# Performance work log

Hardware: AMD Instinct MI355X
Metric: run time of the kernel (lower is better)

The kernel has to match this reference:

```python
"""One inference step (DEPTH=2 layers) of a hybrid causal decoder trunk, run for a prompt group and a sample group with shared weights.

Layer i uses token mixer (i mod 2): layer 0 = multi-scale causal pooling mixer (PoolFormer style), layer 1 = multi-scale retention (RetNet, chunkwise-recurrent form). Every layer: x += mixer(rmsnorm(x)); x += convffn(rmsnorm(x)); x += sigmoid(rmsnorm(x) @ Wg) * (p[i] @ Wp). Final RMSNorm.

Inputs:
  x_prompt (BATCH, SEQ, D_MODEL), x_sample (DEC_BATCH, DEC_SEQ, D_MODEL)
  p_prompt (DEPTH, BATCH, SEQ, PLE_DIM), p_sample (DEPTH, DEC_BATCH, DEC_SEQ, PLE_DIM)
  state_pool (N_POOL_LAYERS, DEC_BATCH, POOL_BUF, D_MODEL): last 15 normalised mixer-input rows
  state_ret (N_RET_LAYERS, DEC_BATCH, RET_HEADS, RET_DK, RET_DV): retention recurrent state
  state_conv (DEPTH, DEC_BATCH, CONV_W-1, 2*FFN_DIM): last 2 up-projected ConvFFN rows
Output tuple:
  (y_prompt (BATCH, SEQ, D_MODEL), y_sample (DEC_BATCH, DEC_SEQ, D_MODEL),
   new_pool_prompt (N_POOL_LAYERS, BATCH, POOL_BUF, D_MODEL), new_pool_sample (N_POOL_LAYERS, DEC_BATCH, POOL_BUF, D_MODEL),
   new_ret_prompt (N_RET_LAYERS, BATCH, RET_HEADS, RET_DK, RET_DV), new_ret_sample (N_RET_LAYERS, DEC_BATCH, RET_HEADS, RET_DK, RET_DV),
   new_conv_prompt (DEPTH, BATCH, CONV_W-1, 2*FFN_DIM), new_conv_sample (DEPTH, DEC_BATCH, CONV_W-1, 2*FFN_DIM))
"""
import jax, jax.numpy as jnp
from jax import lax

D_MODEL = 2048
BATCH = 4
SEQ = 2048
DEPTH = 2
DEC_BATCH = 128
DEC_SEQ = 4
PAST_LEN = 16384

N_MIXERS = 2
N_POOL_LAYERS = (DEPTH + 1) // 2
N_RET_LAYERS = DEPTH // 2
POOL_WINDOWS = (2, 4, 8, 16)
POOL_GROUPS = len(POOL_WINDOWS)
POOL_GW = D_MODEL // POOL_GROUPS
POOL_BUF = max(POOL_WINDOWS) - 1
RET_HEADS = 8
RET_DK = D_MODEL // RET_HEADS
RET_DV = 2 * RET_DK
RET_QK = RET_HEADS * RET_DK
RET_V = RET_HEADS * RET_DV
RET_CHUNK = 128
ROPE_BASE = 10000.0
FFN_DIM = 5632
CONV_W = 3
PLE_DIM = 256
EPS = 1e-6


F32 = jnp.float32


def _rmsnorm(x, g):
    xf = x.astype(F32)
    y = xf * lax.rsqrt(jnp.mean(xf * xf, axis=-1, keepdims=True) + EPS)
    return (y * g.astype(F32)).astype(x.dtype)


def _pool_mixer(h, buf, pos0, w, scale):
    B, T, D = h.shape
    h_ext = jnp.concatenate([buf.astype(h.dtype), h], axis=1)
    cs = jnp.cumsum(h_ext.astype(F32), axis=1)
    cs = jnp.concatenate([jnp.zeros((B, 1, D), F32), cs], axis=1)
    pos = pos0 + jnp.arange(T)
    P = POOL_BUF
    outs = []
    for gi, win in enumerate(POOL_WINDOWS):
        sl = slice(gi * POOL_GW, (gi + 1) * POOL_GW)
        hi = cs[:, P + 1:P + 1 + T, sl]
        lo = cs[:, P + 1 - win:P + 1 - win + T, sl]
        cnt = jnp.minimum(pos + 1, win).astype(F32)[None, :, None]
        d = (hi - lo) / cnt - h[..., sl].astype(F32)
        outs.append(jnp.einsum('btc,cd->btd', d.astype(h.dtype), w[gi]))
    y = jnp.concatenate(outs, axis=-1) * scale
    return y, h_ext[:, -P:]


def _rotary(x, pos):
    half = RET_DK // 2
    inv = ROPE_BASE ** (-jnp.arange(half, dtype=F32) / half)
    ang = pos.astype(F32)[:, None] * inv[None, :]
    cos, sin = jnp.cos(ang), jnp.sin(ang)
    x1, x2 = x[..., :half], x[..., half:]
    return jnp.concatenate([x1 * cos - x2 * sin, x1 * sin + x2 * cos], axis=-1)


def _retention_decays(C):
    log_g = jnp.log1p(-(2.0 ** (-5.0 - jnp.arange(RET_HEADS, dtype=F32))))
    n = jnp.arange(C, dtype=F32)
    diff = n[:, None] - n[None, :]
    intra = jnp.where(diff >= 0, jnp.exp(log_g[:, None, None] * jnp.maximum(diff, 0.0)), 0.0)
    cross = jnp.exp(log_g[:, None] * (n + 1.0))
    kdec = jnp.exp(log_g[:, None] * (C - 1.0 - n))
    sdec = jnp.exp(log_g * C)
    return intra, cross, kdec, sdec


def _retention(h, s0, pos0, w_in, w_out):
    B, T, _ = h.shape
    proj = jnp.einsum('btd,de->bte', h, w_in)
    q = proj[..., :RET_QK]
    k = proj[..., RET_QK:2 * RET_QK]
    v = proj[..., 2 * RET_QK:2 * RET_QK + RET_V]
    g = proj[..., 2 * RET_QK + RET_V:]

    def heads(t, dh):
        return t.reshape(B, T, RET_HEADS, dh).transpose(0, 2, 1, 3).astype(F32)

    pos = pos0 + jnp.arange(T)
    q = _rotary(heads(q, RET_DK), pos)
    k = _rotary(heads(k, RET_DK), pos) * (RET_DK ** -0.5)
    v = heads(v, RET_DV)
    C = RET_CHUNK if T % RET_CHUNK == 0 else T
    nc = T // C
    intra, cross, kdec, sdec = _retention_decays(C)

    def to_chunks(t):
        return jnp.moveaxis(t.reshape(B, RET_HEADS, nc, C, t.shape[-1]), 2, 0)

    def step(S, qkv):
        qc, kc, vc = qkv
        sc = jnp.einsum('bhnk,bhmk->bhnm', qc, kc) * intra
        o = (jnp.einsum('bhnm,bhmv->bhnv', sc, vc)
             + jnp.einsum('bhnk,bhkv->bhnv', qc, S) * cross[None, :, :, None])
        S = sdec[None, :, None, None] * S + jnp.einsum('bhmk,bhmv->bhkv', kc * kdec[None, :, :, None], vc)
        return S, o

    s_new, o = lax.scan(step, s0.astype(F32), (to_chunks(q), to_chunks(k), to_chunks(v)))
    o = jnp.moveaxis(o, 0, 2).reshape(B, RET_HEADS, T, RET_DV)
    mu = jnp.mean(o, axis=-1, keepdims=True)
    var = jnp.mean(jnp.square(o - mu), axis=-1, keepdims=True)
    o = (o - mu) * lax.rsqrt(var + EPS)
    o = o.transpose(0, 2, 1, 3).reshape(B, T, RET_V)
    y = jnp.einsum('btv,vd->btd', (jax.nn.silu(g.astype(F32)) * o).astype(h.dtype), w_out)
    return y, s_new


def _conv_ffn(h, buf, w_up, cw, cb, w_down):
    T = h.shape[1]
    u = jnp.einsum('btd,df->btf', h, w_up)
    u_ext = jnp.concatenate([buf.astype(u.dtype), u], axis=1)
    c = cw[0] * u_ext[:, :T] + cw[1] * u_ext[:, 1:T + 1] + cw[2] * u_ext[:, 2:T + 2] + cb
    gate, up = c[..., :FFN_DIM], c[..., FFN_DIM:]
    y = jnp.einsum('btf,fd->btd', jax.nn.silu(gate) * up, w_down)
    return y, u_ext[:, -(CONV_W - 1):]


def _trunk(x, p, pool_bufs, ret_states, conv_bufs, pos0, norm_mix, norm_ffn, norm_ple, norm_final,
           pool_w, pool_scale, ret_w_in, ret_w_out, ffn_w_up, ffn_conv_w, ffn_conv_b, ffn_w_down,
           ple_w_proj, ple_w_gate):
    new_pool, new_ret, new_conv = [], [], []
    for i in range(DEPTH):
        h = _rmsnorm(x, norm_mix[i])
        j = i // N_MIXERS
        if i % N_MIXERS == 0:
            y, nb = _pool_mixer(h, pool_bufs[j], pos0, pool_w[j], pool_scale[j])
            new_pool.append(nb)
        else:
            y, ns = _retention(h, ret_states[j], pos0, ret_w_in[j], ret_w_out[j])
            new_ret.append(ns)
        x = x + y
        h = _rmsnorm(x, norm_ffn[i])
        y, nc = _conv_ffn(h, conv_bufs[i], ffn_w_up[i], ffn_conv_w[i], ffn_conv_b[i], ffn_w_down[i])
        new_conv.append(nc)
        x = x + y
        gate = jax.nn.sigmoid(jnp.einsum('btd,de->bte', _rmsnorm(x, norm_ple[i]), ple_w_gate[i]).astype(F32))
        emb = jnp.einsum('btp,pd->btd', p[i].astype(x.dtype), ple_w_proj[i])
        x = x + (gate * emb.astype(F32)).astype(x.dtype)
    return _rmsnorm(x, norm_final), jnp.stack(new_pool), jnp.stack(new_ret), jnp.stack(new_conv)


def setup_inputs(seed: int = 0) -> dict:
    key = jax.random.key(seed)
    ks = jax.random.split(key, 24)
    nrm = jax.random.normal
    F2 = 2 * FFN_DIM
    return {
        "x_prompt": nrm(ks[0], (BATCH, SEQ, D_MODEL), F32),
        "x_sample": nrm(ks[1], (DEC_BATCH, DEC_SEQ, D_MODEL), F32),
        "p_prompt": nrm(ks[2], (DEPTH, BATCH, SEQ, PLE_DIM), F32),
        "p_sample": nrm(ks[3], (DEPTH, DEC_BATCH, DEC_SEQ, PLE_DIM), F32),
        "state_pool": nrm(ks[4], (N_POOL_LAYERS, DEC_BATCH, POOL_BUF, D_MODEL), F32),
        "state_ret": 0.1 * nrm(ks[5], (N_RET_LAYERS, DEC_BATCH, RET_HEADS, RET_DK, RET_DV), F32),
        "state_conv": nrm(ks[6], (DEPTH, DEC_BATCH, CONV_W - 1, F2), F32),
        "norm_mix": 1.0 + 0.02 * nrm(ks[7], (DEPTH, D_MODEL), F32),
        "norm_ffn": 1.0 + 0.02 * nrm(ks[8], (DEPTH, D_MODEL), F32),
        "norm_ple": 1.0 + 0.02 * nrm(ks[9], (DEPTH, D_MODEL), F32),
        "norm_final": 1.0 + 0.02 * nrm(ks[10], (D_MODEL,), F32),
        "pool_w": nrm(ks[11], (N_POOL_LAYERS, POOL_GROUPS, POOL_GW, POOL_GW), F32) * POOL_GW ** -0.5,
        "pool_scale": 0.5 + 0.05 * nrm(ks[12], (N_POOL_LAYERS, D_MODEL), F32),
        "ret_w_in": nrm(ks[13], (N_RET_LAYERS, D_MODEL, 2 * RET_QK + 2 * RET_V), F32) * D_MODEL ** -0.5,
        "ret_w_out": nrm(ks[14], (N_RET_LAYERS, RET_V, D_MODEL), F32) * RET_V ** -0.5,
        "ffn_w_up": nrm(ks[15], (DEPTH, D_MODEL, F2), F32) * D_MODEL ** -0.5,
        "ffn_conv_w": 0.5 * nrm(ks[16], (DEPTH, CONV_W, F2), F32),
        "ffn_conv_b": 0.01 * nrm(ks[17], (DEPTH, F2), F32),
        "ffn_w_down": nrm(ks[18], (DEPTH, FFN_DIM, D_MODEL), F32) * FFN_DIM ** -0.5,
        "ple_w_proj": nrm(ks[19], (DEPTH, PLE_DIM, D_MODEL), F32) * PLE_DIM ** -0.5,
        "ple_w_gate": nrm(ks[20], (DEPTH, D_MODEL, D_MODEL), F32) * D_MODEL ** -0.5,
    }


def reference(x_prompt, x_sample, p_prompt, p_sample, state_pool, state_ret, state_conv,
              norm_mix, norm_ffn, norm_ple, norm_final, pool_w, pool_scale, ret_w_in, ret_w_out,
              ffn_w_up, ffn_conv_w, ffn_conv_b, ffn_w_down, ple_w_proj, ple_w_gate):
    dt = x_prompt.dtype
    zero_pool = jnp.zeros((N_POOL_LAYERS, BATCH, POOL_BUF, D_MODEL), dt)
    zero_ret = jnp.zeros((N_RET_LAYERS, BATCH, RET_HEADS, RET_DK, RET_DV), F32)
    zero_conv = jnp.zeros((DEPTH, BATCH, CONV_W - 1, 2 * FFN_DIM), dt)
    y_prompt, pool_p, ret_p, conv_p = _trunk(
        x_prompt, p_prompt, zero_pool, zero_ret, zero_conv, 0,
        norm_mix, norm_ffn, norm_ple, norm_final, pool_w, pool_scale, ret_w_in, ret_w_out,
        ffn_w_up, ffn_conv_w, ffn_conv_b, ffn_w_down, ple_w_proj, ple_w_gate)
    y_sample, pool_s, ret_s, conv_s = _trunk(
        x_sample, p_sample, state_pool, state_ret, state_conv, PAST_LEN,
        norm_mix, norm_ffn, norm_ple, norm_final, pool_w, pool_scale, ret_w_in, ret_w_out,
        ffn_w_up, ffn_conv_w, ffn_conv_b, ffn_w_down, ple_w_proj, ple_w_gate)
    return (y_prompt, y_sample, pool_p, pool_s, ret_p, ret_s, conv_p, conv_s)
```

## Files before the change

kernel.hip:

```cpp
#include <hip/hip_runtime.h>
#include <cstdio>
#include <cstdint>

#ifndef MK_ONE_LAUNCH
#define MK_ONE_LAUNCH 1
#endif

#ifndef PROBE_DUP
#define PROBE_DUP 0
#endif
#define REP(k) _Pragma("unroll") for (int rep_ = 0; rep_ < 1 + ((PROBE_DUP >> (k)) & 1); ++rep_)
#define LAS __attribute__((address_space(3)))
#define GAS __attribute__((address_space(1)))
typedef unsigned short bf16;
typedef short bf16x8 __attribute__((ext_vector_type(8)));
typedef short s16x4 __attribute__((ext_vector_type(4)));
typedef float f32x4 __attribute__((ext_vector_type(4)));
typedef float f32x2 __attribute__((ext_vector_type(2)));
typedef unsigned u32x4 __attribute__((ext_vector_type(4)));
typedef unsigned u32x2 __attribute__((ext_vector_type(2)));
typedef GAS unsigned gu32;

constexpr int D = 2048, NB = 4, SEQ = 2048, DB = 128, DS = 4;
constexpr int MP = NB * SEQ, MS = DB * DS, M = MP + MS;
// ... 294 lines not shown

struct EpiUp {
    static constexpr bool RSTD = true; static constexpr int PRE = 0, PB = 1;
    bf16* U; const float* ssq_in; float* convP; float* convS;
    template <int NV> __device__ __forceinline__ void seg(int row, int cseg, int pn, const f32x4* v0, const f32x4* v1, float rs, bool smp, const f32x4*) const {
        float* cbase = smp ? convS : convP;
        int crow = -1;
        if (!smp) { const int t = row & (SEQ - 1); if (t >= SEQ - 2) crow = (row >> 11) * 2 + (t - (SEQ - 2)); }
        else { const int s_ = row - MP, t = s_ & 3; if (t >= 2) crow = (s_ >> 2) * 2 + (t - 2); }
        const unsigned ub = (unsigned)(row * F2 + pn * BM + cseg) * 2u;
#pragma unroll
        for (int bj = 0; bj < 2; ++bj) { const f32x4* v = bj ? v1 : v0; f32x4 r[NV];
#pragma unroll
            for (int n = 0; n < NV; ++n) r[n] = v[n] * rs;
            stg(U, ub + bj * HALF * 2, PackT<NV>::pack(r));
            if (crow >= 0) {
#pragma unroll
                for (int n = 0; n < NV; ++n) stg(cbase, (unsigned)(crow * F2 + bj * FF + pn * HALF + cseg + 4 * n) * 4u, r[n]); } }
    }
};

struct EpiPle {
    static constexpr bool RSTD = true; static constexpr int PRE = 4, PB = 4;
    const bf16* xbin; const bf16* emb; const float* ssq_in; bf16* xb; float* ssq_out;
    template <int NV> __device__ __forceinline__ void pre(int row, int cseg, int pn, bool, f32x4* buf) const {
        const unsigned oe = (unsigned)(row * D + pn * BM + cseg);
#pragma unroll
        for (int bj = 0; bj < 2; ++bj) {
            if (NV == 2) { buf[bj] = __builtin_bit_cast(f32x4, ldg<u32x4>(xbin, (oe + bj * HALF) * 2u)); buf[2 + bj] = __builtin_bit_cast(f32x4, ldg<u32x4>(emb, (oe + bj * HALF) * 2u)); }
            else { const u32x2 x2 = ldg<u32x2>(xbin, (oe + bj * HALF) * 2u), e2 = ldg<u32x2>(emb, (oe + bj * HALF) * 2u);
                buf[bj] = __builtin_bit_cast(f32x4, (u32x4){x2.x, x2.y, 0u, 0u}); buf[2 + bj] = __builtin_bit_cast(f32x4, (u32x4){e2.x, e2.y, 0u, 0u}); } }
    }
    template <int NV> __device__ __forceinline__ void seg(int row, int cseg, int pn, const f32x4* v0, const f32x4* v1, float rs, bool, const f32x4* buf) const {
        const unsigned oe = (unsigned)(row * D + pn * BM + cseg);
        float ss = 0.f;
#pragma unroll
        for (int bj = 0; bj < 2; ++bj) { const f32x4* v = bj ? v1 : v0; f32x4 r[NV], e[2], x[2];
            const u32x4 xw = __builtin_bit_cast(u32x4, buf[bj]), ew = __builtin_bit_cast(u32x4, buf[2 + bj]);
            x[0] = (f32x4){bflo(xw.x), bfhi(xw.x), bflo(xw.y), bfhi(xw.y)}; x[1] = (f32x4){bflo(xw.z), bfhi(xw.z), bflo(xw.w), bfhi(xw.w)};
            e[0] = (f32x4){bflo(ew.x), bfhi(ew.x), bflo(ew.y), bfhi(ew.y)}; e[1] = (f32x4){bflo(ew.z), bfhi(ew.z), bflo(ew.w), bfhi(ew.w)};
#pragma unroll
            for (int n = 0; n < NV; ++n) { const f32x4 a = v[n] * rs;
#pragma unroll
                for (int k = 0; k < 4; ++k) r[n][k] = x[n][k] + sigmoid_f(a[k]) * e[n][k]; }
            stg(xb, (oe + bj * HALF) * 2u, PackT<NV>::pack(r)); ss += sumsq<NV>(r); }
        ss += __shfl_xor(ss, 16); ss += __shfl_xor(ss, 32);
        if ((__builtin_amdgcn_mbcnt_hi(~0u, __builtin_amdgcn_mbcnt_lo(~0u, 0u)) >> 4) == 0u) unsafeAtomicAdd(ssq_out + row, ss);
    }
};

struct EpiPleFin {
    static constexpr bool FIN = true;
    const bf16* xin; const bf16* emb; const float* ssq_in; float* ssq_out; const float* gfin; float* out; unsigned* pcnt; unsigned* tmo;
    template <int NV> __device__ __forceinline__ float row(int row, int cseg, int pn, f32x4* v0, f32x4* v1, float rs) const {
        const unsigned oe = (unsigned)(row * D + pn * BM + cseg);
        f32x4 xb_[2][NV]; typename PackT<NV>::T eb[2], xw[2];
#pragma unroll
        for (int bj = 0; bj < 2; ++bj) { eb[bj] = ldg<typename PackT<NV>::T>(emb, (oe + bj * HALF) * 2u); xw[bj] = ldg<typename PackT<NV>::T>(xin, (oe + bj * HALF) * 2u); }
#pragma unroll
        for (int bj = 0; bj < 2; ++bj) PackT<NV>::unpack(xw[bj], xb_[bj]);
        float ss = 0.f;
#pragma unroll
        for (int bj = 0; bj < 2; ++bj) { f32x4* v = bj ? v1 : v0; f32x4 e[NV]; PackT<NV>::unpack(eb[bj], e);
#pragma unroll
            for (int n = 0; n < NV; ++n) { const f32x4 a = v[n] * rs; f32x4 r;
#pragma unroll
                for (int k = 0; k < 4; ++k) r[k] = xb_[bj][n][k] + sigmoid_f(a[k]) * e[n][k];
                v[n] = r; ss += (r[0] * r[0] + r[1] * r[1]) + (r[2] * r[2] + r[3] * r[3]); } }
        ss += __shfl_xor(ss, 16); ss += __shfl_xor(ss, 32);
        return ss;
    }
    __device__ __forceinline__ void tile(Acc& acc, const Unit& u, int wr, int wc, int fr, int fq) const {
        const int row0 = u.pm * BM + wr * 64 + fr, cseg = wc * 32 + 8 * fq;
        float rsv[2][4];
#pragma unroll
        for (int ai = 0; ai < 2; ++ai)
#pragma unroll
            for (int m = 0; m < 4; ++m) rsv[ai][m] = ldg<float>(ssq_in, (unsigned)(row0 + ai * HALF + m * 16) * 4u);
#pragma unroll
        for (int ai = 0; ai < 2; ++ai)
#pragma unroll
            for (int m = 0; m < 4; ++m) { const int r_ = row0 + ai * HALF + m * 16;
                const float ss = row<2>(r_, cseg, u.pn, acc[ai][0][m], acc[ai][1][m], __builtin_amdgcn_rsqf(rsv[ai][m] * (1.f / D) + EPS));
                if (fq == 0) unsafeAtomicAdd(ssq_out + r_, ss); }
    }
    __device__ __forceinline__ void strip(f32x4 (&accx)[2], const Unit& u, int wr, int wc, int fr, int fq) const {
        const int r_ = MP + 16 * u.pm + fr, cseg = wc * 32 + 8 * fq + 4 * wr;
        const float ss = row<1>(r_, cseg, u.pn, &accx[0], &accx[1], __builtin_amdgcn_rsqf(ldg<float>(ssq_in, (unsigned)r_ * 4u) * (1.f / D) + EPS));
        if (fq == 0) unsafeAtomicAdd(ssq_out + r_, ss);
    }
    __device__ __forceinline__ void finish(Acc& acc, f32x4 (&accx)[2], const Unit& u, int wr, int wc, int fr, int fq, int wid) const {
        asm volatile("s_waitcnt vmcnt(0)\n\ts_barrier" ::: "memory");
        if (wid == 0 && fr == 0 && fq == 0) {
            unsigned* c = pcnt + 64 * u.pm;
            __hip_atomic_fetch_add(c, 1u, __ATOMIC_RELAXED, __HIP_MEMORY_SCOPE_AGENT);
            unsigned sp = 0u;
            while (__hip_atomic_load(c, __ATOMIC_RELAXED, __HIP_MEMORY_SCOPE_AGENT) < 8u) { __builtin_amdgcn_s_sleep(1);
                if (++sp > (1u << 22)) { __hip_atomic_store(tmo, 0x900u | (unsigned)u.pm, __ATOMIC_RELAXED, __HIP_MEMORY_SCOPE_AGENT); break; } }
        }
        asm volatile("s_waitcnt vmcnt(0) lgkmcnt(0)\n\ts_barrier" ::: "memory");
        const int row0 = u.pm * BM + wr * 64 + fr, cseg = wc * 32 + 8 * fq;
        float sq[2][4];
#pragma unroll
        for (int ai = 0; ai < 2; ++ai)
#pragma unroll
            for (int m = 0; m < 4; ++m) sq[ai][m] = __builtin_bit_cast(float, __hip_atomic_load((const unsigned*)(ssq_out + row0 + ai * HALF + m * 16), __ATOMIC_RELAXED, __HIP_MEMORY_SCOPE_AGENT));
        const int rx = MP + 16 * u.pm + fr;
        const float sqx = __builtin_bit_cast(float, __hip_atomic_load((const unsigned*)(ssq_out + rx), __ATOMIC_RELAXED, __HIP_MEMORY_SCOPE_AGENT));
        f32x4 g4[2][2];
#pragma unroll
        for (int bj = 0; bj < 2; ++bj)
#pragma unroll
            for (int n = 0; n < 2; ++n) g4[bj][n] = ldg<f32x4>(gfin, (unsigned)(u.pn * BM + bj * HALF + cseg + 4 * n) * 4u);
#pragma unroll
        for (int ai = 0; ai < 2; ++ai)
#pragma unroll
            for (int m = 0; m < 4; ++m) { const float rs = __builtin_amdgcn_rsqf(sq[ai][m] * (1.f / D) + EPS); const unsigned oe = (unsigned)((row0 + ai * HALF + m * 16) * D + u.pn * BM + cseg);
#pragma unroll
                for (int bj = 0; bj < 2; ++bj)
#pragma unroll
                    for (int n = 0; n < 2; ++n) stg(out, (oe + bj * HALF + 4 * n) * 4u, acc[ai][bj][m][n] * rs * g4[bj][n]); }
        { const float rs = __builtin_amdgcn_rsqf(sqx * (1.f / D) + EPS); const unsigned oe = (unsigned)(rx * D + u.pn * BM + cseg + 4 * wr);
#pragma unroll
          for (int bj = 0; bj < 2; ++bj) stg(out, (oe + bj * HALF) * 4u, accx[bj] * rs * g4[bj][wr]); }
    }
};

struct EpiRetIn {
    static constexpr bool RSTD = true; static constexpr int PRE = 0, PB = 1;
    bf16* P; const float* ssq_in; const float* rope;
    template <int NV> __device__ __forceinline__ void seg(int row, int cseg, int pn, const f32x4* v0, const f32x4* v1, float rs, bool smp, const f32x4*) const {
        const int kind = pn < 8 ? 0 : (pn < 16 ? 1 : (pn < 32 ? 2 : 3));
        const unsigned pb = (unsigned)(row * NPROJ + pn * BM + cseg) * 2u;
        f32x4 o1[NV], o2[NV];
        if (kind <= 1) {
            const int pi = smp ? SEQ + ((row - MP) & 3) : (row & (SEQ - 1));
            float sc = rs;
            if (kind == 1) sc *= 0.0625f * (smp ? 1.f : __builtin_amdgcn_exp2f(-(float)((row & 127) + 1) * gamma_l2(pn - 8)));
#pragma unroll
            for (int n = 0; n < NV; ++n) { const f32x4 c = ldg<f32x4>(rope, (unsigned)(pi * 128 + cseg + 4 * n) * 4u), s_ = ldg<f32x4>(rope, (unsigned)((NPOS + pi) * 128 + cseg + 4 * n) * 4u);
                const f32x4 x1 = v0[n] * sc, x2 = v1[n] * sc;
                o1[n] = x1 * c - x2 * s_; o2[n] = x1 * s_ + x2 * c; }
        } else {
#pragma unroll
            for (int n = 0; n < NV; ++n) { o1[n] = v0[n] * rs; o2[n] = v1[n] * rs;
                if (kind == 3) {
#pragma unroll
                    for (int k = 0; k < 4; ++k) { o1[n][k] = silu_f(o1[n][k]); o2[n][k] = silu_f(o2[n][k]); } } }
        }
        stg(P, pb, PackT<NV>::pack(o1)); stg(P, pb + HALF * 2, PackT<NV>::pack(o2));
    }
};

#ifndef ROT_DPP
#define ROT_DPP 1
#endif
#if ROT_DPP
__device__ __forceinline__ float rot1(float x, int) { return __int_as_float(__builtin_amdgcn_update_dpp(0, __float_as_int(x), 0x121  , 0xf, 0xf, false)); }
#else
__device__ __forceinline__ float rot1(float x, int addr) { return __int_as_float(__builtin_amdgcn_ds_bpermute(addr, __float_as_int(x))); }
#endif
__device__ __forceinline__ f32x4 rot4(f32x4 v, int addr) { f32x4 r; r.x = rot1(v.x, addr); r.y = rot1(v.y, addr); r.z = rot1(v.z, addr); r.w = rot1(v.w, addr); return r; }
__device__ __forceinline__ f32x4 sel4(bool c, f32x4 a, f32x4 b) { return (f32x4){c ? a[0] : b[0], c ? a[1] : b[1], c ? a[2] : b[2], c ? a[3] : b[3]}; }
struct EpiUpAct {
    static constexpr bool FIN = false;
    bf16* ACT; const float* ssq_in; float* convP; float* convS; const float* cw; const float* cb; const float* sconv; float* ubnd; LAS float* xch;
    __device__ __forceinline__ void tile(Acc& acc, const Unit& u, int wr, int wc, int fr, int fq) const {
        const int row0 = u.pm * BM + wr * 64 + fr, cseg = wc * 32 + 8 * fq; const bool smp = u.pm >= MP / BM;
        { float rsv[2][4];
#pragma unroll
          for (int ai = 0; ai < 2; ++ai)
#pragma unroll
            for (int m = 0; m < 4; ++m) rsv[ai][m] = ldg<float>(ssq_in, (unsigned)(row0 + ai * HALF + m * 16) * 4u);
#pragma unroll
          for (int ai = 0; ai < 2; ++ai)
#pragma unroll
            for (int m = 0; m < 4; ++m) { const float rs = __builtin_amdgcn_rsqf(rsv[ai][m] * (1.f / D) + EPS);
#pragma unroll
                for (int bj = 0; bj < 2; ++bj)
#pragma unroll
                    for (int n = 0; n < 2; ++n) acc[ai][bj][m][n] = acc[ai][bj][m][n] * rs; } }
        { float* cbase = smp ? convS : convP;
#pragma unroll
          for (int ai = 0; ai < 2; ++ai)
#pragma unroll
            for (int m = 0; m < 4; ++m) { const int row = row0 + ai * HALF + m * 16; int crow = -1;
                if (!smp) { const int t = row & (SEQ - 1); if (t >= SEQ - 2) crow = (row >> 11) * 2 + (t - (SEQ - 2)); }
                else { const int s_ = row - MP, t = s_ & 3; if (t >= 2) crow = (s_ >> 2) * 2 + (t - 2); }
                if (crow >= 0) {
#pragma unroll
                    for (int bj = 0; bj < 2; ++bj)
#pragma unroll
                        for (int n = 0; n < 2; ++n) stg(cbase, (unsigned)(crow * F2 + bj * FF + u.pn * HALF + cseg + 4 * n) * 4u, acc[ai][bj][m][n]); } } }
        if (fr >= 14) {
#pragma unroll
            for (int ai = 0; ai < 2; ++ai)
#pragma unroll
                for (int bj = 0; bj < 2; ++bj)
#pragma unroll
                    for (int n = 0; n < 2; ++n) *(LAS f32x4*)(xch + ((ai * 2 + wr) * 2 + (fr - 14)) * 256 + bj * HALF + cseg + 4 * n) = acc[ai][bj][3][n]; }
        if (!smp) {
            if (wr == 0 && fr < 2) {
#pragma unroll
                for (int bj = 0; bj < 2; ++bj)
#pragma unroll
                    for (int n = 0; n < 2; ++n) stg(ubnd, (unsigned)((u.pm * 4 + fr) * F2 + u.pn * BM + bj * HALF + cseg + 4 * n) * 4u, acc[0][bj][0][n]); }
            if (wr == 1 && fr >= 14) {
#pragma unroll
                for (int bj = 0; bj < 2; ++bj)
#pragma unroll
                    for (int n = 0; n < 2; ++n) stg(ubnd, (unsigned)((u.pm * 4 + 2 + (fr - 14)) * F2 + u.pn * BM + bj * HALF + cseg + 4 * n) * 4u, acc[1][bj][3][n]); }
        }
        asm volatile("s_waitcnt lgkmcnt(0)\n\ts_barrier" ::: "memory");
        const int lane = fq * 16 + fr, baddr = ((lane & 48) | ((fr - 1) & 15)) * 4;
        const bool f1 = fr >= 1, t1 = (fr & 3) >= 1;
#pragma unroll
        for (int n = 0; n < 2; ++n) {
            const int f4 = u.pn * HALF + cseg + 4 * n;
            f32x4 wg[3], wu[3];
#pragma unroll
            for (int j = 0; j < 3; ++j) { wg[j] = ldg<f32x4>(cw, (unsigned)(j * F2 + f4) * 4u); wu[j] = ldg<f32x4>(cw, (unsigned)(j * F2 + FF + f4) * 4u); }
            const f32x4 bg = ldg<f32x4>(cb, (unsigned)f4 * 4u), bu = ldg<f32x4>(cb, (unsigned)(FF + f4) * 4u);
            f32x4 rgp = (f32x4){0.f, 0.f, 0.f, 0.f}, rup = rgp, r1gp = rgp, r1up = rgp;
#pragma unroll
            for (int ai = 0; ai < 2; ++ai)
#pragma unroll
                for (int m = 0; m < 4; ++m) {
                    const int row = row0 + ai * HALF + m * 16;
                    const f32x4 cg = acc[ai][0][m][n], cu = acc[ai][1][m][n];
                    const f32x4 rg = rot4(cg, baddr), ru = rot4(cu, baddr);
                    f32x4 p1g, p1u, p2g, p2u;
                    if (!smp) {
                        if (m == 0) {
                            f32x4 x0g = (f32x4){0.f, 0.f, 0.f, 0.f}, x1g = x0g, x0u = x0g, x1u = x0g;
                            const int bi = ai * 2 + wr;
                            if (bi > 0) { const LAS float* xp = xch + ((bi - 1) * 2) * 256 + cseg + 4 * n;
                                x0g = *(const LAS f32x4*)xp; x1g = *(const LAS f32x4*)(xp + 256); x0u = *(const LAS f32x4*)(xp + HALF); x1u = *(const LAS f32x4*)(xp + 256 + HALF); }
                            p1g = sel4(f1, rg, x1g); p1u = sel4(f1, ru, x1u);
                            const f32x4 r1g = rot4(p1g, baddr), r1u = rot4(p1u, baddr);
                            p2g = sel4(f1, r1g, x0g); p2u = sel4(f1, r1u, x0u); r1gp = r1g; r1up = r1u;
                        } else {
                            p1g = sel4(f1, rg, rgp); p1u = sel4(f1, ru, rup);
                            const f32x4 r1g = rot4(p1g, baddr), r1u = rot4(p1u, baddr);
                            p2g = sel4(f1, r1g, r1gp); p2u = sel4(f1, r1u, r1up); r1gp = r1g; r1up = r1u;
                        }
                    } else {
                        const unsigned so = (unsigned)(((row - MP) >> 2) * 2 * F2 + f4) * 4u;
                        const f32x4 s0g = ldg<f32x4>(sconv, so), s1g = ldg<f32x4>(sconv, so + F2 * 4u), s0u = ldg<f32x4>(sconv, so + FF * 4u), s1u = ldg<f32x4>(sconv, so + (F2 + FF) * 4u);
                        p1g = sel4(t1, rg, s1g); p1u = sel4(t1, ru, s1u);
                        const f32x4 r1g = rot4(p1g, baddr), r1u = rot4(p1u, baddr);
                        p2g = sel4(t1, r1g, s0g); p2u = sel4(t1, r1u, s0u);
                    }
                    rgp = rg; rup = ru;
                    const f32x4 gg = wg[0] * p2g + wg[1] * p1g + wg[2] * cg + bg, uu = wu[0] * p2u + wu[1] * p1u + wu[2] * cu + bu;
                    u32x2 w; w.x = pk2(silu_f(gg[0]) * uu[0], silu_f(gg[1]) * uu[1]); w.y = pk2(silu_f(gg[2]) * uu[2], silu_f(gg[3]) * uu[3]);
                    stg(ACT, (unsigned)(row * FF + f4) * 2u, w);
                }
        }
    }
    __device__ __forceinline__ void strip(const f32x4 (&)[2], const Unit&, int, int, int, int) const {}
};
}

#define XB_TMO      128
#define XB_XCNT(j)  (256  + 64 * (j))
#define XB_XSUB(j)  (1280 + 64 * (j))
#define XB_XGEN(j)  (2304 + 64 * (j))
#define XB_TOP      3328
#define XB_TOPGEN   3392
#define XCD_BAR_WORDS 3456
#define XB_SPIN_CAP (1u << 22)
__device__ __forceinline__ unsigned xb_ld(unsigned* p)              { return __hip_atomic_load(p, __ATOMIC_RELAXED, __HIP_MEMORY_SCOPE_AGENT); }
__device__ __forceinline__ unsigned xb_add(unsigned* p, unsigned v) { return __hip_atomic_fetch_add(p, v, __ATOMIC_RELAXED, __HIP_MEMORY_SCOPE_AGENT); }
__device__ __forceinline__ unsigned xb_xcc_id() { return (unsigned)__builtin_amdgcn_s_getreg((3 << 11) | 20) & 0xFu; }
#define XB_SPIN(cond, bar) do { unsigned _sp = 0; while (cond) { __builtin_amdgcn_s_sleep(1); \
    if ((++_sp & 255u) == 0u) { if (xb_ld(&(bar)[XB_TMO])) break; if (_sp > XB_SPIN_CAP) { atomicAdd(&(bar)[XB_TMO], 1u); break; } } } } while (0)
struct XcdBarrier { unsigned* bar; unsigned x; volatile LAS unsigned* st; };
__device__ __forceinline__ XcdBarrier xcd_barrier_post(unsigned* bar, volatile LAS unsigned* st) {
    XcdBarrier b; b.bar = bar; b.x = xb_xcc_id(); b.st = st;
    if (threadIdx.x == 0) (void)xb_add(&bar[XB_XCNT(b.x)], 1u);
    return b;
}
__device__ __forceinline__ void xcd_barrier_complete(unsigned* bar, unsigned x, unsigned& nloc, unsigned& nx) {
    const unsigned G = gridDim.x * gridDim.y * gridDim.z;
    unsigned sum, cnt, mine, sp = 0u;
    for (;;) {
        sum = 0u; cnt = 0u; mine = 0u;
#pragma unroll
        for (unsigned j = 0; j < 16; ++j) { const unsigned c = xb_ld(&bar[XB_XCNT(j)]); sum += c; cnt += (c > 0u) ? 1u : 0u; mine = (j == x) ? c : mine; }
        if (sum == G) break;
        __builtin_amdgcn_s_sleep(1);
        if ((++sp & 255u) == 0u) { if (xb_ld(&bar[XB_TMO])) break; if (sp > XB_SPIN_CAP) { atomicAdd(&bar[XB_TMO], 1u); break; } }
    }
    nloc = mine > 0u ? mine : 1u; nx = cnt > 0u ? cnt : 1u;
}
__device__ __forceinline__ void xcd_barrier(const XcdBarrier& b, int wave_s) {
    asm volatile("s_waitcnt vmcnt(0)" ::: "memory");
    __syncthreads();
    if (wave_s == 0 && __builtin_amdgcn_mbcnt_hi(~0u, __builtin_amdgcn_mbcnt_lo(~0u, 0u)) == 0u) {
        unsigned* bar = b.bar;
        __builtin_amdgcn_s_waitcnt(0);
        unsigned nloc = b.st[0], nx = b.st[1];
        if (nloc == 0u) { xcd_barrier_complete(bar, b.x, nloc, nx); b.st[0] = nloc; b.st[1] = nx; }
        const unsigned old = xb_add(&bar[XB_XSUB(b.x)], 1u);
        const unsigned gen = old / nloc;
        if (old + 1u == (gen + 1u) * nloc) {
// ... 367 lines not shown
#pragma unroll
        for (int j = 0; j < 4; ++j) s += qs[n * 256 + lane + 64 * j] * ks[m * 256 + lane + 64 * j];
        s = wave_sum(s);
        if (lane == 0) scs[pr] = (m <= n) ? s * __builtin_amdgcn_exp2f((float)(n - m) * l2g) : 0.f; }
    __syncthreads();
    { const int m = tid >> 7, c = (tid & 127) * 2; const float kd = __builtin_amdgcn_exp2f((float)(3 - m) * l2g); ks[m * 256 + c] *= kd; ks[m * 256 + c + 1] *= kd; }
    __syncthreads();
    const int kq = tid >> 7, v4 = tid & 127;
    f32x4 vv[4];
#pragma unroll
    for (int m = 0; m < 4; ++m) { const u32x2 w = *(const u32x2*)(PROJ + (r0 + m) * NPROJ + 4096 + h * DV + 4 * v4); vv[m] = (f32x4){bflo(w.x), bfhi(w.x), bflo(w.y), bfhi(w.y)}; }
    const float sdec = __builtin_amdgcn_exp2f(4.f * l2g);
    const char* Sin = (const char*)(a.in[5] + ((size_t)(b * RH + h) * DK) * DV);
    char* Sout = (char*)(a.out + O_RS + ((size_t)(b * RH + h) * DK) * DV);
    const unsigned slane = (unsigned)(kq * 64 * DV + 4 * v4) * 4u;
    f32x4 oa[4];
#pragma unroll
    for (int n = 0; n < 4; ++n) oa[n] = (f32x4){0.f, 0.f, 0.f, 0.f};
    f32x4 sa[16], sb[16];
#define SLOAD(buf, g) do { _Pragma("unroll") for (int i = 0; i < 16; ++i) buf[i] = __builtin_nontemporal_load((const f32x4*)(Sin + (size_t)((g) * 16 + i) * DV * 4 + slane)); } while (0)
#define SCOMP(buf, g) do { _Pragma("unroll") for (int i = 0; i < 16; ++i) { const int k = kq * 64 + (g) * 16 + i; \
        _Pragma("unroll") for (int n = 0; n < 4; ++n) oa[n] += buf[i] * qs[n * 256 + k]; \
        f32x4 sn = buf[i] * sdec; \
        _Pragma("unroll") for (int m = 0; m < 4; ++m) sn += vv[m] * ks[m * 256 + k]; \
        __builtin_nontemporal_store(sn, (f32x4*)(Sout + (size_t)((g) * 16 + i) * DV * 4 + slane)); } } while (0)
    SLOAD(sa, 0); SLOAD(sb, 1); SCOMP(sa, 0); SLOAD(sa, 2); SCOMP(sb, 1); SLOAD(sb, 3); SCOMP(sa, 2); SCOMP(sb, 3);
#undef SLOAD
#undef SCOMP
#pragma unroll
    for (int n = 0; n < 4; ++n) *(LAS f32x4*)(red + ((kq * 4 + n) * 512 + 4 * v4)) = oa[n];
    __syncthreads();
    { const int n = tid >> 7;
        f32x4 o = *(LAS f32x4*)(red + ((0 * 4 + n) * 512 + 4 * v4)) + *(LAS f32x4*)(red + ((1 * 4 + n) * 512 + 4 * v4)) + *(LAS f32x4*)(red + ((2 * 4 + n) * 512 + 4 * v4)) + *(LAS f32x4*)(red + ((3 * 4 + n) * 512 + 4 * v4));
        o = o * __builtin_amdgcn_exp2f((float)(n + 1) * l2g);
#pragma unroll
        for (int m = 0; m < 4; ++m) o += vv[m] * scs[n * 4 + m];
        float s1 = (o[0] + o[1]) + (o[2] + o[3]), s2 = (o[0] * o[0] + o[1] * o[1]) + (o[2] * o[2] + o[3] * o[3]);
        s1 = wave_sum(s1); s2 = wave_sum(s2);
        if (lane == 0) { stat[wave * 2] = s1; stat[wave * 2 + 1] = s2; }
        __syncthreads();
        const float t1 = stat[(2 * n) * 2] + stat[(2 * n + 1) * 2], t2 = stat[(2 * n) * 2 + 1] + stat[(2 * n + 1) * 2 + 1];
        const float mu = t1 * (1.f / DV), var = t2 * (1.f / DV) - mu * mu, rstd = __builtin_amdgcn_rsqf(var + EPS);
        const u32x2 gw = *(const u32x2*)(PROJ + (r0 + n) * NPROJ + 8192 + h * DV + 4 * v4);
        u32x2 w; w.x = pk2(bflo(gw.x) * (o[0] - mu) * rstd, bfhi(gw.x) * (o[1] - mu) * rstd); w.y = pk2(bflo(gw.y) * (o[2] - mu) * rstd, bfhi(gw.y) * (o[3] - mu) * rstd);
        *(u32x2*)(OB + (r0 + n) * 4096 + h * DV + 4 * v4) = w;
    }
    __syncthreads();
}

__device__ __forceinline__ void act_fixup(const Args& a, int layer, int pm, int wave_s) {
    LAUNDER_TID();
    if ((pm & 7) == 0 || pm >= MP / 256) return;
    const float* ub = (const float*)(a.ws + WS_UBND); bf16* ACT = (bf16*)(a.ws + WS_ACT);
    const float* cw = a.in[16] + (size_t)layer * 3 * F2; const float* cb = a.in[17] + (size_t)layer * F2;
    for (int g4 = tid; g4 < FF / 4; g4 += NT) {
        const int f = 4 * g4, ug = 256 * (f >> 7) + (f & 127), uu = ug + 128;
        const float* pr = ub + (size_t)((pm - 1) * 4) * F2; const float* cu_ = ub + (size_t)(pm * 4) * F2;
        const f32x4 m2g = *(const f32x4*)(pr + 2 * F2 + ug), m1g = *(const f32x4*)(pr + 3 * F2 + ug), z0g = *(const f32x4*)(cu_ + ug), z1g = *(const f32x4*)(cu_ + F2 + ug);
        const f32x4 m2u = *(const f32x4*)(pr + 2 * F2 + uu), m1u = *(const f32x4*)(pr + 3 * F2 + uu), z0u = *(const f32x4*)(cu_ + uu), z1u = *(const f32x4*)(cu_ + F2 + uu);
        const f32x4 w0g = *(const f32x4*)(cw + f), w1g = *(const f32x4*)(cw + F2 + f), w2g = *(const f32x4*)(cw + 2 * F2 + f), bg = *(const f32x4*)(cb + f);
        const f32x4 w0u = *(const f32x4*)(cw + FF + f), w1u = *(const f32x4*)(cw + F2 + FF + f), w2u = *(const f32x4*)(cw + 2 * F2 + FF + f), bu = *(const f32x4*)(cb + FF + f);
        const f32x4 g0 = w0g * m2g + w1g * m1g + w2g * z0g + bg, u0 = w0u * m2u + w1u * m1u + w2u * z0u + bu;
        const f32x4 g1 = w0g * m1g + w1g * z0g + w2g * z1g + bg, u1 = w0u * m1u + w1u * z0u + w2u * z1u + bu;
        u32x2 o0, o1;
        o0.x = pk2(silu_f(g0[0]) * u0[0], silu_f(g0[1]) * u0[1]); o0.y = pk2(silu_f(g0[2]) * u0[2], silu_f(g0[3]) * u0[3]);
        o1.x = pk2(silu_f(g1[0]) * u1[0], silu_f(g1[1]) * u1[1]); o1.y = pk2(silu_f(g1[2]) * u1[2], silu_f(g1[3]) * u1[3]);
        *(u32x2*)(ACT + (size_t)(pm * 256) * FF + f) = o0; *(u32x2*)(ACT + (size_t)(pm * 256 + 1) * FF + f) = o1;
    }
}

__device__ __forceinline__ void gn_phase(const Args& a, int wave_s) {
    LAUNDER_TID();
    const int G = gridDim.x, gw = blockIdx.x * NWAVES + wave, NGW = G * NWAVES;
    const bf16* PROJ = (const bf16*)(a.ws + WS_PROJ); bf16* OB = (bf16*)(a.ws + WS_OB);
    for (int it0 = gw * 4; it0 < MP * RH; it0 += NGW * 4) {
        u32x4 ov[4], gv[4];
#pragma unroll
        for (int q = 0; q < 4; ++q) { const int it = it0 + q, row = it >> 3, h = it & 7;
            ov[q] = *(const u32x4*)(OB + (size_t)row * 4096 + h * DV + 8 * lane); gv[q] = *(const u32x4*)(PROJ + (size_t)row * NPROJ + 8192 + h * DV + 8 * lane); }
#pragma unroll
        for (int q = 0; q < 4; ++q) { const int it = it0 + q, row = it >> 3, h = it & 7;
            float o[8] = {bflo(ov[q].x), bfhi(ov[q].x), bflo(ov[q].y), bfhi(ov[q].y), bflo(ov[q].z), bfhi(ov[q].z), bflo(ov[q].w), bfhi(ov[q].w)};
            const float g[8] = {bflo(gv[q].x), bfhi(gv[q].x), bflo(gv[q].y), bfhi(gv[q].y), bflo(gv[q].z), bfhi(gv[q].z), bflo(gv[q].w), bfhi(gv[q].w)};
            float s1 = 0.f, s2 = 0.f;
#pragma unroll
            for (int e = 0; e < 8; ++e) { s1 += o[e]; s2 += o[e] * o[e]; }
            s1 = wave_sum(s1); s2 = wave_sum(s2);
            const float mu = s1 * (1.f / DV), var = s2 * (1.f / DV) - mu * mu, rstd = __builtin_amdgcn_rsqf(var + EPS);
#pragma unroll
            for (int e = 0; e < 8; ++e) o[e] = g[e] * (o[e] - mu) * rstd;
            u32x4 w; w.x = pk2(o[0], o[1]); w.y = pk2(o[2], o[3]); w.z = pk2(o[4], o[5]); w.w = pk2(o[6], o[7]);
            *(u32x4*)(OB + (size_t)row * 4096 + h * DV + 8 * lane) = w; }
    }
}

__device__ __forceinline__ void final_phase(const Args& a, const bf16* xs, const float* ssq, int wave_s) {
    LAUNDER_TID();
    const int G = gridDim.x, gw = blockIdx.x * NWAVES + wave, NGW = G * NWAVES;
    const float* gf = a.in[10];
    for (int row = gw; row < M; row += NGW) {
        const float rs = row_rstd(ssq, row);
#pragma unroll
        for (int j = 0; j < 4; ++j) { const int c = 8 * lane + 512 * j; const u32x4 w = *(const u32x4*)(xs + (size_t)row * D + c);
            const f32x4 g0 = *(const f32x4*)(gf + c), g1 = *(const f32x4*)(gf + c + 4);
            *(f32x4*)(a.out + (size_t)row * D + c) = (f32x4){bflo(w.x), bfhi(w.x), bflo(w.y), bfhi(w.y)} * rs * g0;
            *(f32x4*)(a.out + (size_t)row * D + c + 4) = (f32x4){bflo(w.z), bfhi(w.z), bflo(w.w), bfhi(w.w)} * rs * g1; }
    }
}

constexpr int NPH = 15;
__global__ void __launch_bounds__(NT, 2) fwd_kernel(Args args) {
    extern __shared__ __attribute__((aligned(16))) unsigned char lds_raw[];
    LAS unsigned char* lds = (LAS unsigned char*)lds_raw;
    const int tid = threadIdx.x;
    const int wave_s = __builtin_amdgcn_readfirstlane(tid >> 6);
    const int G = gridDim.x;
    unsigned char* ws = args.ws;
    for (int u = tid; u < (LDS_BYTES - LDSCTL_OFF) / 4; u += NT) ((LAS unsigned*)(lds + LDSCTL_OFF))[u] = 0u;
    __syncthreads();
    XcdBarrier bar; bar.bar = (unsigned*)(ws + WS_CTL) + CW_BAR; bar.x = 0; bar.st = nullptr;
    const int lo = args.ph_lo, hi = args.ph_hi;
    if (hi - lo > 1) bar = xcd_barrier_post((unsigned*)(ws + WS_CTL) + CW_BAR, (volatile LAS unsigned*)(lds + MISC_OFF) + 8);
#define IN(k) (lo <= (k) && (k) < hi)
#define SEAM(k) do { if (IN(k) && IN((k) + 1)) xcd_barrier(bar, wave_s); } while (0)
#define SEAM2(k, k2) do { if (IN(k) && IN(k2)) xcd_barrier(bar, wave_s); } while (0)
    float* XSA = (float*)(ws + WS_XSA); float* XSB = (float*)(ws + WS_XSB);
    bf16* XB0 = (bf16*)(ws + WS_XB0); bf16* XB1 = (bf16*)(ws + WS_XB1);
#define SSQV(k) ((float*)(ws + WS_SSQV + (k) * SSQV_STRIDE))
#define SSQO(k) SSQV(rep_ ? 6 : (k))
    pg8::StaticOrder S;

    if (IN(0)) REP(0) { p0_prologue(args, lds, wave_s); }
    SEAM(0);
#define GEMM_RUN(XT, EPI, ...) do { S.init((XT) ? MP : M, NN_, G, (int)blockIdx.x); const pg8::EPI e_ __VA_ARGS__; const pg8::EpiDrive<pg8::EPI> E(e_); pg8::gemm_phase<pg8::EpiDrive<pg8::EPI>, XT>(lds, g, S, E, wave_s); } while (0)
#define EMB_FILL(l) do { const int nu_ = (M / 256) * (F2 / 256), r_ = (nu_ + G - 1) / G, ns_ = r_ * G - nu_; \
        pg8::Gemm g{(const bf16*)(ws + WS_PB) + (size_t)(l) * M * PLE, (const bf16*)(ws + WS_WP) + (size_t)(l) * D * PLE, PLE, PLE, 0}; \
        if (ns_ > 0) S.init(MP, D, ns_, (int)blockIdx.x - (G - ns_)); else S.init(MP, D, G, (int)blockIdx.x); \
        const pg8::EpiBf16 e_{(bf16*)(ws + ((l) ? WS_EMB1 : WS_EMB0)), nullptr}; const pg8::EpiDrive<pg8::EpiBf16> E(e_); pg8::gemm_phase<pg8::EpiDrive<pg8::EpiBf16>, true>(lds, g, S, E, wave_s); } while (0)
    if (IN(1)) REP(1) {
        { constexpr int NN_ = D; pg8::Gemm g{(const bf16*)(ws + WS_DPRE), (const bf16*)(ws + WS_WPOOL), D, 512, 2}; GEMM_RUN(true, EpiRes, {args.in[0], args.in[1], nullptr, XB0, SSQO(0), args.in[12], nullptr}); }
    }
    SEAM(1);
    if (IN(2)) REP(2) { constexpr int NN_ = F2; pg8::Gemm g{XB0, (const bf16*)(ws + WS_WUP), D, D, 0}; S.init(M, NN_, G, (int)blockIdx.x); const pg8::EpiUpAct E{(bf16*)(ws + WS_ACT), SSQV(0), args.out + O_CP, args.out + O_CS, args.in[16], args.in[17], args.in[6], (float*)(ws + WS_UBND), (LAS float*)(lds + XCH_OFF)}; pg8::gemm_phase<pg8::EpiUpAct, false>(lds, g, S, E, wave_s); }
    if (IN(2)) EMB_FILL(0);
#if defined(PROBE_VAR)
    if (IN(2)) { pg8::Gemm g{XB0, (const bf16*)(ws + WS_WUP), D, D, 0}; S.init(M, F2, G, (int)blockIdx.x); const pg8::EpiBf16 e_{(bf16*)(ws + WS_U + 16 * MiB), nullptr}; const pg8::EpiDrive<pg8::EpiBf16> E(e_); pg8::gemm_phase<pg8::EpiDrive<pg8::EpiBf16>, false, PROBE_VAR>(lds, g, S, E, wave_s); }
#endif
    SEAM2(2, 4);
    if (IN(4)) REP(4) { constexpr int NN_ = D; { pg8::Unit u_; S.init(MP, D, G, (int)blockIdx.x); for (int i = 0; S.next(i, u_); ++i) act_fixup(args, 0, u_.pm, wave_s); asm volatile("s_waitcnt vmcnt(0)" ::: "memory"); __syncthreads(); }
        pg8::Gemm g{(const bf16*)(ws + WS_ACT), (const bf16*)(ws + WS_WDN), FF, FF, 0}; GEMM_RUN(true, EpiRes, {nullptr, nullptr, XB0, XB1, SSQO(1), nullptr, nullptr}); }
    SEAM(4);
    if (IN(5)) REP(5) { constexpr int NN_ = D; pg8::Gemm g{XB1, (const bf16*)(ws + WS_WG), D, D, 0}; GEMM_RUN(true, EpiPle, {XB1, (const bf16*)(ws + WS_EMB0), SSQV(1), XB0, SSQO(2)}); }
    SEAM(5);
#define STAGGER(n) do { const int sj_ = ((int)blockIdx.x >> 3) & 7; for (int si_ = 0; si_ < sj_; ++si_) __builtin_amdgcn_s_sleep(n); } while (0)
    if (IN(6)) REP(6) { constexpr int NN_ = NPROJ; STAGGER(39); pg8::Gemm g{XB0, (const bf16*)(ws + WS_WIN), D, D, 0}; GEMM_RUN(true, EpiRetIn, {(bf16*)(ws + WS_PROJ), SSQV(2), (const float*)(ws + WS_ROPE)}); }
    SEAM(6);
    if (IN(7)) REP(7) {
        const int bx = blockIdx.x, half = (bx >> 3) & 1, rank = (bx >> 4) * 8 + (bx & 7), nh = G / 2;
        if (G % 16 != 0) { for (int it = bx; it < NB * RH * 8; it += G) ret_prompt_item(args, lds, it, wave_s); __syncthreads(); for (int it = bx; it < DB * RH; it += G) ret_sample_item(args, lds, it, wave_s); }
        else if (half == 0) {
            const int prank = (G == 256) ? (((bx & 7) * 2 + (bx >> 7)) * 8 + ((bx >> 4) & 7)) : rank;
            REP(16) for (int it = prank; it < NB * RH * 8; it += nh) ret_prompt_item(args, lds, it, wave_s); }
        else { REP(17) for (int it = rank; it < DB * RH; it += nh) ret_sample_item(args, lds, it, wave_s); }
    }
    SEAM(7);
    if (IN(8)) gn_phase(args, wave_s);
    SEAM(8);
    if (IN(9)) REP(9) { constexpr int NN_ = D; pg8::Gemm g{(const bf16*)(ws + WS_OB), (const bf16*)(ws + WS_WOUT), 4096, 4096, 0}; GEMM_RUN(true, EpiRes, {nullptr, nullptr, XB0, XB1, SSQO(3), nullptr, nullptr}); }
    SEAM(9);
    if (IN(10)) REP(10) { constexpr int NN_ = F2; pg8::Gemm g{XB1, (const bf16*)(ws + WS_WUP) + (size_t)F2 * D, D, D, 0}; S.init(M, NN_, G, (int)blockIdx.x); const pg8::EpiUpAct E{(bf16*)(ws + WS_ACT), SSQV(3), args.out + O_CP + (size_t)NB * 2 * F2, args.out + O_CS + (size_t)DB * 2 * F2, args.in[16] + (size_t)3 * F2, args.in[17] + F2, args.in[6] + (size_t)DB * 2 * F2, (float*)(ws + WS_UBND), (LAS float*)(lds + XCH_OFF)}; pg8::gemm_phase<pg8::EpiUpAct, false>(lds, g, S, E, wave_s); }
    if (IN(10)) EMB_FILL(1);
    SEAM2(10, 12);
    if (IN(12)) REP(12) { constexpr int NN_ = D; { pg8::Unit u_; S.init(MP, D, G, (int)blockIdx.x); for (int i = 0; S.next(i, u_); ++i) act_fixup(args, 1, u_.pm, wave_s); asm volatile("s_waitcnt vmcnt(0)" ::: "memory"); __syncthreads(); }
        pg8::Gemm g{(const bf16*)(ws + WS_ACT), (const bf16*)(ws + WS_WDN) + (size_t)D * FF, FF, FF, 0}; GEMM_RUN(true, EpiRes, {nullptr, nullptr, XB1, XB0, SSQO(4), nullptr, nullptr}); }
    SEAM(12);
    const bool fuse_fin = (G == (MP / 256) * (D / 256));
    if (IN(13)) { constexpr int NN_ = D; pg8::Gemm g{XB0, (const bf16*)(ws + WS_WG) + (size_t)D * D, D, D, 0};
        if (fuse_fin) { S.init(MP, NN_, G, (int)blockIdx.x);
            const pg8::EpiPleFin E{XB0, (const bf16*)(ws + WS_EMB1), SSQV(4), SSQV(5), args.in[10], args.out, (unsigned*)(ws + WS_CTL) + CW_PCNT, (unsigned*)(ws + WS_CTL)};
            pg8::gemm_phase<pg8::EpiPleFin, true>(lds, g, S, E, wave_s); }
        else { const int rep_ = 0; (void)rep_; GEMM_RUN(true, EpiPle, {XB0, (const bf16*)(ws + WS_EMB1), SSQV(4), XB1, SSQV(5)}); } }
    if (!fuse_fin) { SEAM(13);
        if (IN(14)) final_phase(args, XB1, SSQV(5), wave_s); }
#undef IN
#undef SEAM
}

extern "C" void kernel_launch(void* const* d_in, const int* in_sizes, int n_in, void* d_out, int out_size, void* d_ws, size_t ws_size, hipStream_t stream) {
    static int grid = 0;
    if (grid == 0) {
        if (n_in != 21 || (size_t)out_size != O_END || ws_size < WS_END) { fprintf(stderr, "kernel_launch: unexpected sizes n_in %d out %d ws %zu\n", n_in, out_size, ws_size); grid = -1; return; }
        int dev = 0, cus = 0, per_cu = 0;
        if (hipGetDevice(&dev) != hipSuccess || hipDeviceGetAttribute(&cus, hipDeviceAttributeMultiprocessorCount, dev) != hipSuccess) { grid = -1; return; }
        if (hipFuncSetAttribute((const void*)fwd_kernel, hipFuncAttributeMaxDynamicSharedMemorySize, LDS_BYTES) != hipSuccess) { fprintf(stderr, "kernel_launch: hipFuncSetAttribute failed\n"); grid = -1; return; }
        if (hipOccupancyMaxActiveBlocksPerMultiprocessor(&per_cu, (const void*)fwd_kernel, NT, LDS_BYTES) != hipSuccess || per_cu < 1) { fprintf(stderr, "kernel_launch: occupancy query says %d\n", per_cu); }
        (void)hipGetLastError();
        grid = cus;
    }
    if (grid < 0) return;
    if (hipMemsetAsync((char*)d_ws + WS_CTL, 0, CTL_ZERO_BYTES, stream) != hipSuccess) return;
    Args a{};
    for (int i = 0; i < 21; ++i) a.in[i] = (const float*)d_in[i];
    a.out = (float*)d_out; a.ws = (unsigned char*)d_ws;
#if MK_ONE_LAUNCH
    a.ph_lo = 0; a.ph_hi = NPH;
    hipLaunchKernelGGL(fwd_kernel, dim3(grid), dim3(NT), LDS_BYTES, stream, a);
#else
    for (int p = 0; p < NPH; ++p) { a.ph_lo = p; a.ph_hi = p + 1; hipLaunchKernelGGL(fwd_kernel, dim3(grid), dim3(NT), LDS_BYTES, stream, a); }
#endif
}
```

Baseline: 2.335 ms.

## Fold sample rows into prompt tiles for retention input projection epilogue

Replaces the retention input projection phase with a finish-style epilogue in which the 512 sample-group rows ride along as an extra strip of each prompt tile (accx), so the GEMM schedule covers only the prompt M range. The rope cos/sin for successive 16-row steps is advanced by an angle-addition recurrence instead of being reloaded from the table each time, and the start-up sleep stagger is removed. The aim is to drop the separate sample tiles and some rope loads. In exchange the epilogue carries more register state, and the recurrence adds a small rounding drift.

```diff
diff --git a/kernel.hip b/kernel.hip
--- a/kernel.hip
+++ b/kernel.hip
@@ -470,6 +470,70 @@
     }
 };
 
+struct EpiRetIn2 {
+    static constexpr bool FIN = true;
+    bf16* P; const float* ssq_in; const float* rope;
+    __device__ __forceinline__ void tile(const Acc&, const Unit&, int, int, int, int) const {}
+    __device__ __forceinline__ void strip(const f32x4 (&)[2], const Unit&, int, int, int, int) const {}
+    __device__ __forceinline__ void finish(Acc& acc, f32x4 (&accx)[2], const Unit& u, int wr, int wc, int fr, int fq, int) const {
+        const int pn = u.pn, kind = pn < 8 ? 0 : (pn < 16 ? 1 : (pn < 32 ? 2 : 3));
+        const int row0 = u.pm * BM + wr * 64 + fr, cseg = wc * 32 + 8 * fq, xrow = MP + 16 * u.pm + fr, xseg = cseg + 4 * wr;
+        float rsv[2][4];
+#pragma unroll
+        for (int ai = 0; ai < 2; ++ai)
+#pragma unroll
+            for (int m = 0; m < 4; ++m) rsv[ai][m] = ldg<float>(ssq_in, (unsigned)(row0 + ai * HALF + m * 16) * 4u);
+        const float rsx = ldg<float>(ssq_in, (unsigned)xrow * 4u);
+        const unsigned xb_ = (unsigned)(xrow * NPROJ + pn * BM + xseg) * 2u;
+        if (kind <= 1) {
+            f32x4 c[2][2], s_[2][2], dc[2], ds[2];
+#pragma unroll
+            for (int ai = 0; ai < 2; ++ai) { const int pi = (row0 + ai * HALF) & (SEQ - 1);
+#pragma unroll
+                for (int n = 0; n < 2; ++n) { c[ai][n] = ldg<f32x4>(rope, (unsigned)(pi * 128 + cseg + 4 * n) * 4u); s_[ai][n] = ldg<f32x4>(rope, (unsigned)((NPOS + pi) * 128 + cseg + 4 * n) * 4u); } }
+#pragma unroll
+            for (int n = 0; n < 2; ++n) { dc[n] = ldg<f32x4>(rope, (unsigned)(16 * 128 + cseg + 4 * n) * 4u); ds[n] = ldg<f32x4>(rope, (unsigned)((NPOS + 16) * 128 + cseg + 4 * n) * 4u); }
+            const int pix = SEQ + ((xrow - MP) & 3);
+            const f32x4 cx = ldg<f32x4>(rope, (unsigned)(pix * 128 + xseg) * 4u), sx = ldg<f32x4>(rope, (unsigned)((NPOS + pix) * 128 + xseg) * 4u);
+            const float l2g = (kind == 1) ? gamma_l2(pn - 8) : 0.f, ksc = (kind == 1) ? 0.0625f : 1.f;
+#pragma unroll
+            for (int ai = 0; ai < 2; ++ai)
+#pragma unroll
+                for (int m = 0; m < 4; ++m) { const int row = row0 + ai * HALF + m * 16;
+                    const float sc = __builtin_amdgcn_rsqf(rsv[ai][m] * (1.f / D) + EPS) * ksc * __builtin_amdgcn_exp2f(-(float)((row & 127) + 1) * l2g);
+                    f32x4 o1[2], o2[2];
+#pragma unroll
+                    for (int n = 0; n < 2; ++n) { const f32x4 x1 = acc[ai][0][m][n] * sc, x2 = acc[ai][1][m][n] * sc; o1[n] = x1 * c[ai][n] - x2 * s_[ai][n]; o2[n] = x1 * s_[ai][n] + x2 * c[ai][n]; }
+                    const unsigned pb = (unsigned)(row * NPROJ + pn * BM + cseg) * 2u;
+                    stg(P, pb, PackT<2>::pack(o1)); stg(P, pb + HALF * 2, PackT<2>::pack(o2));
+                    if (m < 3) {
+#pragma unroll
+                        for (int n = 0; n < 2; ++n) { const f32x4 cn = c[ai][n] * dc[n] - s_[ai][n] * ds[n], sn = s_[ai][n] * dc[n] + c[ai][n] * ds[n]; c[ai][n] = cn; s_[ai][n] = sn; } } }
+            { const float sc = __builtin_amdgcn_rsqf(rsx * (1.f / D) + EPS) * ksc; const f32x4 x1 = accx[0] * sc, x2 = accx[1] * sc;
+              const f32x4 o1 = x1 * cx - x2 * sx, o2 = x1 * sx + x2 * cx;
+              stg(P, xb_, PackT<1>::pack(&o1)); stg(P, xb_ + HALF * 2, PackT<1>::pack(&o2)); }
+        } else {
+#pragma unroll
+            for (int ai = 0; ai < 2; ++ai)
+#pragma unroll
+                for (int m = 0; m < 4; ++m) { const int row = row0 + ai * HALF + m * 16; const float rs = __builtin_amdgcn_rsqf(rsv[ai][m] * (1.f / D) + EPS);
+                    f32x4 o1[2], o2[2];
+#pragma unroll
+                    for (int n = 0; n < 2; ++n) { o1[n] = acc[ai][0][m][n] * rs; o2[n] = acc[ai][1][m][n] * rs;
+                        if (kind == 3) {
+#pragma unroll
+                            for (int k = 0; k < 4; ++k) { o1[n][k] = silu_f(o1[n][k]); o2[n][k] = silu_f(o2[n][k]); } } }
+                    const unsigned pb = (unsigned)(row * NPROJ + pn * BM + cseg) * 2u;
+                    stg(P, pb, PackT<2>::pack(o1)); stg(P, pb + HALF * 2, PackT<2>::pack(o2)); }
+            { const float rs = __builtin_amdgcn_rsqf(rsx * (1.f / D) + EPS); f32x4 o1 = accx[0] * rs, o2 = accx[1] * rs;
+              if (kind == 3) {
+#pragma unroll
+                  for (int k = 0; k < 4; ++k) { o1[k] = silu_f(o1[k]); o2[k] = silu_f(o2[k]); } }
+              stg(P, xb_, PackT<1>::pack(&o1)); stg(P, xb_ + HALF * 2, PackT<1>::pack(&o2)); }
+        }
+    }
+};
+
 #ifndef ROT_DPP
 #define ROT_DPP 1
 #endif
@@ -1143,8 +1207,7 @@
     SEAM(4);
     if (IN(5)) REP(5) { constexpr int NN_ = D; pg8::Gemm g{XB1, (const bf16*)(ws + WS_WG), D, D, 0}; GEMM_RUN(true, EpiPle, {XB1, (const bf16*)(ws + WS_EMB0), SSQV(1), XB0, SSQO(2)}); }
     SEAM(5);
-#define STAGGER(n) do { const int sj_ = ((int)blockIdx.x >> 3) & 7; for (int si_ = 0; si_ < sj_; ++si_) __builtin_amdgcn_s_sleep(n); } while (0)
-    if (IN(6)) REP(6) { constexpr int NN_ = NPROJ; STAGGER(39); pg8::Gemm g{XB0, (const bf16*)(ws + WS_WIN), D, D, 0}; GEMM_RUN(true, EpiRetIn, {(bf16*)(ws + WS_PROJ), SSQV(2), (const float*)(ws + WS_ROPE)}); }
+    if (IN(6)) REP(6) { constexpr int NN_ = NPROJ; pg8::Gemm g{XB0, (const bf16*)(ws + WS_WIN), D, D, 0}; S.init(MP, NN_, G, (int)blockIdx.x); const pg8::EpiRetIn2 E{(bf16*)(ws + WS_PROJ), SSQV(2), (const float*)(ws + WS_ROPE)}; pg8::gemm_phase<pg8::EpiRetIn2, true>(lds, g, S, E, wave_s); }
     SEAM(6);
     if (IN(7)) REP(7) {
         const int bx = blockIdx.x, half = (bx >> 3) & 1, rank = (bx >> 4) * 8 + (bx & 7), nh = G / 2;
```

Result: no change. 2.296 ms, median of 2 (-1.6%).
